# Optimization experiments

Measured on AMD Instinct MI355X. Metric: run time of the kernel, lower is better.

Reference implementation:

```python
import jax
import jax.numpy as jnp
from jax import lax

D_MODEL = 1024
BATCH = 2
SEQ = 8192
DEPTH = 2

GRID_W = 64
CTX_LEN = 256
N_MOD = 9
D_FF = ((8 * D_MODEL // 3 + 127) // 128) * 128
EPS = 1e-6

N_GROUPS = 4
GROUP_W = D_MODEL // N_GROUPS
MIX_W = N_GROUPS * GROUP_W

CONV_K = 31
LN_EPS = 1e-5
LRU_BLOCKS = 4
LRU_CONV_K = 4
LRU_C = 8.0
RWKV_HEAD = 64
RWKV_HEADS = GROUP_W // RWKV_HEAD
DECAY_LORA = 64
AAA_LORA = 64
GATE_LORA = 128
GN_EPS = 64e-5
QK_NOPE = 64
QK_ROPE = 32
V_HEAD = 64
MLA_HEADS = GROUP_W // V_HEAD
Q_LORA = 256
KV_LORA = 128
ROPE_BASE = 10000.0
Q_BLOCK = 128
SM_SCALE = (QK_NOPE + QK_ROPE) ** -0.5

A_COLS = 2 * GROUP_W
B_COLS = 2 * GROUP_W
C_COLS = 3 * GROUP_W + DECAY_LORA + AAA_LORA + GATE_LORA
D_COLS = Q_LORA + KV_LORA + QK_ROPE
IN_COLS = A_COLS + B_COLS + C_COLS + D_COLS
IN_SPLITS = (A_COLS, A_COLS + B_COLS, A_COLS + B_COLS + C_COLS)
RWKV_SPLITS = (GROUP_W, 2 * GROUP_W, 3 * GROUP_W, 3 * GROUP_W + DECAY_LORA,
               3 * GROUP_W + DECAY_LORA + AAA_LORA)


def rms_norm(x, gain=None):
    xf = x.astype(jnp.float32)
    y = xf * lax.rsqrt(jnp.mean(xf * xf, axis=-1, keepdims=True) + EPS)
    if gain is not None:
        y = y * gain.astype(jnp.float32)
    return y.astype(x.dtype)


def layer_norm(x, gain, bias):
    xf = x.astype(jnp.float32)
    mu = jnp.mean(xf, axis=-1, keepdims=True)
    var = jnp.mean(jnp.square(xf - mu), axis=-1, keepdims=True)
    y = (xf - mu) * lax.rsqrt(var + LN_EPS)
    return (y * gain.astype(jnp.float32) + bias.astype(jnp.float32)).astype(x.dtype)


def group_norm_heads(y, gain, bias):
    yf = y.astype(jnp.float32)
    mu = jnp.mean(yf, axis=-1, keepdims=True)
    var = jnp.mean(jnp.square(yf - mu), axis=-1, keepdims=True)
    yn = (yf - mu) * lax.rsqrt(var + GN_EPS)
    g = gain.astype(jnp.float32).reshape(RWKV_HEADS, RWKV_HEAD)
    b = bias.astype(jnp.float32).reshape(RWKV_HEADS, RWKV_HEAD)
    return (yn * g + b).astype(y.dtype)


def l2_normalize(t):
    tf = t.astype(jnp.float32)
    return (tf * lax.rsqrt(jnp.maximum(jnp.sum(tf * tf, axis=-1, keepdims=True), 1e-24))).astype(t.dtype)


def modulate(x, shift, scale):
    return rms_norm(x) * (1 + scale) + shift


def swiglu(h, w13, w2):
    gate, up = jnp.split(h @ w13, 2, axis=-1)
    return (jax.nn.silu(gate) * up) @ w2


def depthwise_conv(x, w, b, pad_left, pad_right):
    y = lax.conv_general_dilated(
        x, w[:, None, :].astype(x.dtype), window_strides=(1,),
        padding=((pad_left, pad_right),), dimension_numbers=('NWC', 'WIO', 'NWC'),
        feature_group_count=x.shape[-1])
    return y + b


def token_shift(u, mu_prev, mu_next):
    zero = jnp.zeros_like(u[:, :1])
    prev = jnp.concatenate([zero, u[:, :-1]], axis=1)
    nxt = jnp.concatenate([u[:, 1:], zero], axis=1)
    return u + mu_prev * (prev - u) + mu_next * (nxt - u)


def linear_scan(a, b, h0, reverse):
    def combine(e1, e2):
        a1, b1 = e1
        a2, b2 = e2
        return a1 * a2, a2 * b1 + b2
    a_cum, h = lax.associative_scan(combine, (a, b), reverse=reverse, axis=1)
    return h + a_cum * h0[:, None, :]


def wkv7_scan(r, decay, k, v, kk, b, s0, reverse):
    def step(s, inp):
        r_t, w_t, k_t, v_t, kk_t, b_t = inp
        sa = jnp.einsum('bhvk,bhk->bhv', s, kk_t)
        s = s * w_t[:, :, None, :] - sa[..., None] * b_t[:, :, None, :] + v_t[..., None] * k_t[:, :, None, :]
        return s, jnp.einsum('bhvk,bhk->bhv', s, r_t)
    xs = tuple(jnp.moveaxis(t, 1, 0) for t in (r, decay, k, v, kk, b))
    s_final, ys = lax.scan(step, s0, xs, reverse=reverse)
    return jnp.moveaxis(ys, 0, 1), s_final


def axial_rope_tables(t_len, dtype):
    t = jnp.arange(t_len, dtype=jnp.int32)
    rows = (t // GRID_W).astype(jnp.float32)
    cols = (t % GRID_W).astype(jnp.float32)
    n_freq = QK_ROPE // 4
    inv_freq = ROPE_BASE ** (-jnp.arange(n_freq, dtype=jnp.float32) / n_freq)
    ang = jnp.stack([rows[:, None] * inv_freq, cols[:, None] * inv_freq], axis=1)
    ang = jnp.concatenate([ang, ang], axis=-1).reshape(t_len, QK_ROPE)
    return jnp.cos(ang).astype(dtype), jnp.sin(ang).astype(dtype)


def apply_rope(x, cos, sin):
    xs = x.reshape(x.shape[:-1] + (2, 2, QK_ROPE // 4))
    rot = jnp.stack([-xs[..., 1, :], xs[..., 0, :]], axis=-2).reshape(x.shape)
    return x * cos + rot * sin


def conformer_conv(u, dw_w, dw_b, ln_g, ln_b):
    val, gate = jnp.split(u, 2, axis=-1)
    z = val * jax.nn.sigmoid(gate)
    z = depthwise_conv(z, dw_w, dw_b, CONV_K // 2, CONV_K // 2)
    return jax.nn.silu(layer_norm(z, ln_g, ln_b))


def rglru_mixer(u, uc, need_ctx_out, conv_w, conv_b, w_a, b_a, w_x, b_x, lam):
    pad_l = LRU_CONV_K // 2
    pad_r = LRU_CONV_K - 1 - pad_l

    def prepare(v):
        xb, gb = jnp.split(v, 2, axis=-1)
        return depthwise_conv(xb, conv_w, conv_b, pad_l, pad_r), gb

    def gates(xv, d):
        xh = xv.reshape(xv.shape[:-1] + (LRU_BLOCKS, GROUP_W // LRU_BLOCKS))
        r = jax.nn.sigmoid(jnp.einsum('bthi,hij->bthj', xh, w_a[d]).reshape(xv.shape) + b_a[d])
        i = jax.nn.sigmoid(jnp.einsum('bthi,hij->bthj', xh, w_x[d]).reshape(xv.shape) + b_x[d])
        log_a = -LRU_C * r * jax.nn.softplus(-lam[d])
        return jnp.exp(log_a), jnp.sqrt(-jnp.expm1(2 * log_a)) * (i * xv)

    xl, gl = prepare(u)
    xc, gc = prepare(uc)
    outs_l, outs_c = [], []
    for d, rev in ((0, False), (1, True)):
        a_c, b_c = gates(xc, d)
        h_c = linear_scan(a_c, b_c, jnp.zeros_like(xc[:, 0]), rev)
        h_final = h_c[:, 0] if rev else h_c[:, -1]
        a_l, b_l = gates(xl, d)
        outs_l.append(linear_scan(a_l, b_l, h_final, rev))
        outs_c.append(h_c)
    y_l = (outs_l[0] + outs_l[1]) * jax.nn.gelu(gl)
    y_c = (outs_c[0] + outs_c[1]) * jax.nn.gelu(gc) if need_ctx_out else None
    return y_l, y_c


def rwkv7_mixer(u, uc, need_ctx_out, mu_prev, mu_next, w0, w_up, a0, a_up, g_up,
                k_k, k_a, r_k, gn_g, gn_b):
    def heads(t):
        return t.reshape(t.shape[:-1] + (RWKV_HEADS, RWKV_HEAD))

    def prepare(v):
        v = token_shift(v, mu_prev, mu_next)
        r, k, val, wd, ad, gd = jnp.split(v, RWKV_SPLITS, axis=-1)
        return heads(r), k, heads(val), jnp.tanh(wd), ad, gd, l2_normalize(heads(k * k_k))

    def run(p, d, reverse, s0):
        r, k, v, wd, ad, _, kk = p
        decay = jnp.exp(-jnp.exp(-jax.nn.softplus(-(w0[d] + wd @ w_up[d])) - 0.5))
        a = jax.nn.sigmoid(a0[d] + ad @ a_up[d])
        k_d = heads(k * (1 + (a - 1) * k_a))
        y, s = wkv7_scan(r, heads(decay), k_d, v, kk, kk * heads(a), s0, reverse)
        bonus = jnp.sum(r * k_d * r_k, axis=-1, keepdims=True) * v
        return y, bonus, s

    def readout(p, ys, bonuses):
        g = jax.nn.sigmoid(p[5]) @ g_up
        o = group_norm_heads(ys[0] + ys[1], gn_g, gn_b) + bonuses[0] + bonuses[1]
        return o.reshape(o.shape[:-2] + (GROUP_W,)) * g

    p_l = prepare(u)
    p_c = prepare(uc)
    s0 = jnp.zeros((u.shape[0], RWKV_HEADS, RWKV_HEAD, RWKV_HEAD), u.dtype)
    ys_l, bs_l, ys_c, bs_c = [], [], [], []
    for d, rev in ((0, False), (1, True)):
        y_c, b_c, s_c = run(p_c, d, rev, s0)
        y_l, b_l, _ = run(p_l, d, rev, s_c)
        ys_l.append(y_l)
        bs_l.append(b_l)
        ys_c.append(y_c)
        bs_c.append(b_c)
    out_l = readout(p_l, ys_l, bs_l)
    out_c = readout(p_c, ys_c, bs_c) if need_ctx_out else None
    return out_l, out_c


def mla_mixer(u, uc, need_ctx_out, q_norm, w_uq, kv_norm, w_ukv, cos, sin):
    def queries(v):
        cq = v[..., :Q_LORA]
        return (rms_norm(cq, q_norm) @ w_uq).reshape(v.shape[:2] + (MLA_HEADS, QK_NOPE + QK_ROPE))

    def keys_values(v):
        ckv = v[..., Q_LORA:Q_LORA + KV_LORA]
        k_rope = v[..., Q_LORA + KV_LORA:]
        kv = (rms_norm(ckv, kv_norm) @ w_ukv).reshape(v.shape[:2] + (MLA_HEADS, QK_NOPE + V_HEAD))
        return kv[..., :QK_NOPE], kv[..., QK_NOPE:], k_rope

    def assemble_k(k_nope, k_rope):
        k_rope = jnp.broadcast_to(k_rope[:, :, None, :], k_nope.shape[:-1] + (QK_ROPE,))
        return jnp.concatenate([k_nope, k_rope], axis=-1)

    def attend(q, k, v):
        s = jnp.einsum('bqhd,bkhd->bhqk', q, k, preferred_element_type=jnp.float32) * SM_SCALE
        p = jax.nn.softmax(s, axis=-1).astype(v.dtype)
        return jnp.einsum('bhqk,bkhd->bqhd', p, v)

    q = queries(u)
    q = jnp.concatenate([q[..., :QK_NOPE],
                         apply_rope(q[..., QK_NOPE:], cos[:, None, :], sin[:, None, :])], axis=-1)
    k_nope, v, k_rope = keys_values(u)
    k = assemble_k(k_nope, apply_rope(k_rope, cos, sin))
    k_nope_c, v_c, k_rope_c = keys_values(uc)
    k_c = assemble_k(k_nope_c, k_rope_c)
    k_all = jnp.concatenate([k, k_c], axis=1)
    v_all = jnp.concatenate([v, v_c], axis=1)
    bsz, t_len = q.shape[0], q.shape[1]
    q_blocks = jnp.moveaxis(q.reshape(bsz, t_len // Q_BLOCK, Q_BLOCK, MLA_HEADS, QK_NOPE + QK_ROPE), 1, 0)
    o = lax.map(lambda qb: attend(qb, k_all, v_all), q_blocks)
    o = jnp.moveaxis(o, 0, 1).reshape(bsz, t_len, MLA_HEADS * V_HEAD)
    o_c = None
    if need_ctx_out:
        o_c = attend(queries(uc), k_c, v_c).reshape(bsz, uc.shape[1], MLA_HEADS * V_HEAD)
    return o, o_c


def setup_inputs(seed: int = 0) -> dict:
    key = jax.random.key(seed)
    keys = list(jax.random.split(key, 48))

    def nrm(shape, scale):
        return jax.random.normal(keys.pop(), shape, jnp.float32) * scale

# ... rest of the reference not shown
```

## Files before the change

kernel.hip:

```cpp
#include <hip/hip_runtime.h>
#include <hip/hip_cooperative_groups.h>
#include <cstdio>
#include <cstdint>
namespace cg = cooperative_groups;
namespace pg8 {
#define PG8_LAS __attribute__((address_space(3)))
typedef unsigned short bf16_t;
typedef short bf16x8 __attribute__((ext_vector_type(8)));
typedef float f32x4 __attribute__((ext_vector_type(4)));
typedef unsigned u32x4 __attribute__((ext_vector_type(4)));
constexpr int BM = 256, BK = 64, HALF = 128, HTB = HALF * BK * 2  , STAGE_BYTES = 8 * HTB, NXCD = 8, WGM = 8;

__host__ __device__ __forceinline__ int lds_byte(int r, int c) { const int st = (r >> 4) * 2 + (c >> 5), rr = r & 15, cc = c & 31, ob = rr * 64 + cc * 2; return st * 1024 + (ob ^ (((ob >> 9) & 1) << 5)); }
__host__ __device__ __forceinline__ void stage_rc(int b, int& R, int& C) { const int st = b / 1024, sb = b % 1024, swz = sb ^ (((sb >> 9) & 1) << 5); R = (st >> 1) * 16 + swz / 64; C = (st & 1) * 32 + (swz % 64) / 2; }
__host__ __device__ __forceinline__ int perm32(int rho) { const int n = rho >> 4, i = rho & 15; return 8 * (i >> 2) + 4 * n + (i & 3); }

struct Unit { int pm, pn; };
struct Gemm { const bf16_t* A; const bf16_t* Bt; int M, N, K; };

struct StaticOrder {
    int nM, nN, nwg, G, c;
    __host__ __device__ void init(int M, int N, int G_, int c_) { nM = M / BM; nN = N / BM; nwg = nM * nN; G = G_; c = c_; }
    __host__ __device__ bool next(int i, Unit& u) const {
        const long L = (long)i * G + c; if (L >= nwg) return false;
// ... 541 lines not shown
    constexpr int KSTR = 104, VSTR = 72, KBUF = 64 * KSTR, VBUF = 64 * VSTR;
    bf16* Ks = (bf16*)lds;
    bf16* Vs = (bf16*)lds + 2 * KBUF;
    const int qw = q0 + wave * 32;
    bf16x8 qf[2][3];
#pragma unroll
    for (int qt = 0; qt < 2; ++qt)
#pragma unroll
        for (int ks = 0; ks < 3; ++ks) qf[qt][ks] = *(const bf16x8*)(QB + ((size_t)bh * TT + qw + qt * 16 + fr) * 96 + ks * 32 + fq * 8);
    float mrun[2] = {-1e30f, -1e30f}, lrun[2] = {0.f, 0.f};
    f32x4 o[4][2];
#pragma unroll
    for (int dt = 0; dt < 4; ++dt)
#pragma unroll
        for (int qt = 0; qt < 2; ++qt) o[dt][qt] = (f32x4){0.f, 0.f, 0.f, 0.f};
    const v4u* kg = (const v4u*)(KB + ((size_t)bh * TT + key_lo) * 96);
    const bf16* vg = VT + ((size_t)bh * 64 + (tid >> 3)) * TT + key_lo + (tid & 7) * 8;
    const int kc0 = tid, kc1 = 512 + tid;
    const int ko0 = (kc0 / 12) * KSTR + (kc0 % 12) * 8, ko1 = (kc1 / 12) * KSTR + (kc1 % 12) * 8, vo = (tid >> 3) * VSTR + (tid & 7) * 8;
    v4u rk0, rk1 = {0u, 0u, 0u, 0u}, rv;
    rk0 = kg[kc0]; if (tid < 256) rk1 = kg[kc1]; rv = *(const v4u*)vg;
    *(v4u*)(Ks + ko0) = rk0; if (tid < 256) *(v4u*)(Ks + ko1) = rk1; *(v4u*)(Vs + vo) = rv;
    __syncthreads();
    for (int kt = 0; kt < nkt; ++kt) {
        const int cur = kt & 1;
        if (kt + 1 < nkt) { const v4u* kn = kg + (size_t)(kt + 1) * 768; rk0 = kn[kc0]; if (tid < 256) rk1 = kn[kc1]; rv = *(const v4u*)(vg + (kt + 1) * 64); }
        const bf16* kb = Ks + cur * KBUF; const bf16* vb = Vs + cur * VBUF;
        f32x4 st[4][2];
#pragma unroll
        for (int k4 = 0; k4 < 4; ++k4) {
            st[k4][0] = (f32x4){0.f, 0.f, 0.f, 0.f}; st[k4][1] = st[k4][0];
#pragma unroll
            for (int ks = 0; ks < 3; ++ks) { const bf16x8 kf = *(const bf16x8*)(kb + (k4 * 16 + fr) * KSTR + ks * 32 + fq * 8);
                st[k4][0] = __builtin_amdgcn_mfma_f32_16x16x32_bf16(kf, qf[0][ks], st[k4][0], 0, 0, 0);
                st[k4][1] = __builtin_amdgcn_mfma_f32_16x16x32_bf16(kf, qf[1][ks], st[k4][1], 0, 0, 0); }
        }
        bf16x8 pb[2][2];
#pragma unroll
        for (int qt = 0; qt < 2; ++qt) {
            float mx = st[0][qt][0];
#pragma unroll
            for (int k4 = 0; k4 < 4; ++k4)
#pragma unroll
                for (int j = 0; j < 4; ++j) mx = fmaxf(mx, st[k4][qt][j]);
            mx = fmaxf(mx, __shfl_xor(mx, 16)); mx = fmaxf(mx, __shfl_xor(mx, 32));
            const float mn = fmaxf(mrun[qt], mx), alpha = __builtin_amdgcn_exp2f(mrun[qt] - mn); mrun[qt] = mn;
            float ls = 0.f;
#pragma unroll
            for (int k4 = 0; k4 < 4; ++k4)
#pragma unroll
                for (int j = 0; j < 4; ++j) { const float p = __builtin_amdgcn_exp2f(st[k4][qt][j] - mn); st[k4][qt][j] = p; ls += p; }
            lrun[qt] = lrun[qt] * alpha + ls;
#pragma unroll
            for (int dt = 0; dt < 4; ++dt) o[dt][qt] *= alpha;
#pragma unroll
            for (int u = 0; u < 2; ++u) { v4u w;
                w.x = pg8::cvt_pk_bf16(st[2 * u][qt][0], st[2 * u][qt][1]); w.y = pg8::cvt_pk_bf16(st[2 * u][qt][2], st[2 * u][qt][3]);
                w.z = pg8::cvt_pk_bf16(st[2 * u + 1][qt][0], st[2 * u + 1][qt][1]); w.w = pg8::cvt_pk_bf16(st[2 * u + 1][qt][2], st[2 * u + 1][qt][3]);
                pb[u][qt] = __builtin_bit_cast(bf16x8, w); }
        }
#pragma unroll
        for (int dt = 0; dt < 4; ++dt)
#pragma unroll
            for (int u = 0; u < 2; ++u) {
                const v2u lo = *(const v2u*)(vb + (dt * 16 + fr) * VSTR + 32 * u + 4 * fq), hi = *(const v2u*)(vb + (dt * 16 + fr) * VSTR + 32 * u + 16 + 4 * fq);
                v4u vw; vw.x = lo.x; vw.y = lo.y; vw.z = hi.x; vw.w = hi.y;
                const bf16x8 va = __builtin_bit_cast(bf16x8, vw);
                o[dt][0] = __builtin_amdgcn_mfma_f32_16x16x32_bf16(va, pb[u][0], o[dt][0], 0, 0, 0);
                o[dt][1] = __builtin_amdgcn_mfma_f32_16x16x32_bf16(va, pb[u][1], o[dt][1], 0, 0, 0);
            }
        if (kt + 1 < nkt) { const int nb = cur ^ 1; *(v4u*)(Ks + nb * KBUF + ko0) = rk0; if (tid < 256) *(v4u*)(Ks + nb * KBUF + ko1) = rk1; *(v4u*)(Vs + nb * VBUF + vo) = rv; }
        __syncthreads();
    }
#pragma unroll
    for (int qt = 0; qt < 2; ++qt) {
        float lt = lrun[qt]; lt += __shfl_xor(lt, 16); lt += __shfl_xor(lt, 32);
        const float inv = 1.f / lt;
        const int q = qw + qt * 16 + fr;
        const size_t row = q < TLEN ? (size_t)b * TLEN + q : (size_t)NLAT + b * CTXL + (q - TLEN);
#pragma unroll
        for (int dt = 0; dt < 4; ++dt) { const f32x4 v = o[dt][qt] * inv; v2u w; w.x = pk2(v[0], v[1]); w.y = pk2(v[2], v[3]);
            *(v2u*)(Y + row * DM + 768 + h * 64 + dt * 16 + fq * 4) = w; }
    }
}
__device__ __forceinline__ void lru_prefix(int bd, int tid) {
    unsigned char* ws = karg_ws();
    if (tid >= 256) return;
    const int ch = tid, b = bd >> 1, d = bd & 1;
    const float* __restrict__ SA = (const float*)(ws + M_SEGA); const float* __restrict__ SB = (const float*)(ws + M_SEGB); float* __restrict__ H0 = (float*)(ws + M_H0);
    const int ctile0 = 512 + b * 8, ltile0 = b * 256;
#define LRU_TILE(i_) ((i_) < 8 ? ctile0 + (d ? 7 - (i_) : (i_)) : ltile0 + (d ? 255 - ((i_) - 8) : ((i_) - 8)))
    float hst = 0.f;
    float ca[24], cb[24], na[24], nb[24];
#pragma unroll
    for (int k = 0; k < 24; ++k) { const size_t o = (size_t)(LRU_TILE(k) * 2 + d) * 256 + ch; ca[k] = SA[o]; cb[k] = SB[o]; }
    for (int i0 = 0; i0 < 264; i0 += 24) {
        if (i0 + 24 < 264) {
#pragma unroll
            for (int k = 0; k < 24; ++k) { const size_t o = (size_t)(LRU_TILE(i0 + 24 + k) * 2 + d) * 256 + ch; na[k] = SA[o]; nb[k] = SB[o]; } }
        float hv[24];
#pragma unroll
        for (int k = 0; k < 24; ++k) { hv[k] = hst; hst = ca[k] * hst + cb[k]; }
#pragma unroll
        for (int k = 0; k < 24; ++k) H0[(size_t)(LRU_TILE(i0 + k) * 2 + d) * 256 + ch] = hv[k];
#pragma unroll
        for (int k = 0; k < 24; ++k) { ca[k] = na[k]; cb[k] = nb[k]; }
    }
#undef LRU_TILE
}
__device__ __forceinline__ void lru_rescan(const Args& a, int l, unsigned char* lds, int tile, int tid) {
    unsigned char* ws = karg_ws();
    const int ch = tid & 255, d = tid >> 8;
    const int row0 = tile * 32;
    float hst = ((const float*)(ws + M_H0))[(size_t)(tile * 2 + d) * 256 + ch];
    const float lam = IN(22)[(l * 2 + d) * 256 + ch];
    const float cch = -8.f * log1pf(__expf(-lam));
    const bf16* LR = (const bf16*)(ws + M_LR0 + (size_t)d * A8); const bf16* LIX = (const bf16*)(ws + M_LIX0 + (size_t)d * A8);
    float* hs = (float*)lds;
#pragma unroll 16
    for (int tt = 0; tt < 32; ++tt) { const int t = d ? 31 - tt : tt; const size_t o = (size_t)(row0 + t) * 256 + ch;
        const float al = __expf(cch * bf2f(LR[o])); const float bb = sqrtf(fmaxf(1.f - al * al, 0.f)) * bf2f(LIX[o]);
        hst = al * hst + bb; hs[(d * 32 + t) * 256 + ch] = hst; }
    __syncthreads();
    const bf16* U = (const bf16*)(ws + OFF_HU); bf16* Y = (bf16*)(ws + OFF_XMY);
#pragma unroll 8
    for (int tt = 0; tt < 16; ++tt) { const int t = d * 16 + tt;
        const float y = (hs[t * 256 + ch] + hs[(32 + t) * 256 + ch]) * geluf_(bf2f(U[(size_t)(row0 + t) * UC + 768 + ch]));
        Y[(size_t)(row0 + t) * DM + 256 + ch] = (bf16)f2bf(y); }
    __syncthreads();
}
__device__ __forceinline__ void phase_m2(const Args& a, int l, unsigned char* lds, int G, int bid, int tid) {
    unsigned char* ws = karg_ws();
    const bf16* QB = (const bf16*)(ws + M_QB); const bf16* KB = (const bf16*)(ws + M_KB); const bf16* VT = (const bf16*)(ws + M_VT);
    bf16* Y = (bf16*)(ws + OFF_XMY);
    const int nunits = (l == 0) ? 264 : 256;
    for (int u = bid; u < nunits; u += G) {
        if (u < 256) attn_unit(lds, QB, KB, VT, Y, u >> 7, (u >> 5) & 3, (u & 31) * 256, 0, 132, tid);
        else attn_unit(lds, QB, KB, VT, Y, (u - 256) >> 2, (u - 256) & 3, TLEN, TLEN, 4, tid);
    }
    if (bid >= G - 4) lru_prefix(bid - (G - 4), tid);
}

__device__ __forceinline__ void phase_m3(const Args& a, int l, unsigned char* lds, int G, int bid, int tid) {
    unsigned char* ws = karg_ws();
    const bf16* U = (const bf16*)(ws + OFF_HU);
    const int lane = tid & 63, ch = tid & 255, part = tid >> 8;
    const float* mup = IN(23) + l * 1024; const float* mun = IN(24) + l * 1024;
    bf16* RR = (bf16*)(ws + M_RR); bf16* KKo = (bf16*)(ws + M_KK); bf16* VV = (bf16*)(ws + M_VV); bf16* GC = (bf16*)(ws + M_GC);
    float* kl = (float*)lds;
    float* kkn = (float*)(lds + 32768);
    bf16* twb = (bf16*)(lds + 65536);
    bf16* tab = (bf16*)(lds + 70144);
    bf16* tgb = (bf16*)(lds + 74752);
    for (int tile = bid; tile < NTILE; tile += G) {
        const TileInfo ti = tile_info(tile);
        const int row0 = tile * 32;
        lru_rescan(a, l, lds, tile, ltid());
        {
            const int tid2 = ltid(); const int chunk = tid2 & 127, tg8 = tid2 >> 7, c0 = chunk * 8;
            const bf16* ub = U + (size_t)row0 * UC + 1024 + c0;
            v4u rw[10];
#pragma unroll
            for (int q = 0; q < 10; ++q) { const int tl = tg8 * 8 + q - 1; const int t = ti.t0 + tl;
                rw[q] = (t >= 0 && t < ti.seqlen) ? *(const v4u*)(ub + (ptrdiff_t)tl * UC) : (v4u){0u, 0u, 0u, 0u}; }
            const f32x4 mp0 = *(const f32x4*)(mup + c0), mp1 = *(const f32x4*)(mup + c0 + 4), mn0 = *(const f32x4*)(mun + c0), mn1 = *(const f32x4*)(mun + c0 + 4);
            const float mp[8] = {mp0[0], mp0[1], mp0[2], mp0[3], mp1[0], mp1[1], mp1[2], mp1[3]}, mn[8] = {mn0[0], mn0[1], mn0[2], mn0[3], mn1[0], mn1[1], mn1[2], mn1[3]};
#pragma unroll
            for (int q = 0; q < 8; ++q) { const int tl = tg8 * 8 + q; float ts[8];
#pragma unroll
                for (int e = 0; e < 8; ++e) { const unsigned wm = rw[q][e >> 1], w0 = rw[q + 1][e >> 1], wn = rw[q + 2][e >> 1];
                    const float um = (e & 1) ? __uint_as_float(wm & 0xffff0000u) : __uint_as_float(wm << 16);
                    const float u0 = (e & 1) ? __uint_as_float(w0 & 0xffff0000u) : __uint_as_float(w0 << 16);
                    const float un = (e & 1) ? __uint_as_float(wn & 0xffff0000u) : __uint_as_float(wn << 16);
                    ts[e] = u0 + mp[e] * (um - u0) + mn[e] * (un - u0); }
                if (chunk >= 32 && chunk < 64) { float* kp = kl + tl * 256 + (c0 - 256); *(f32x4*)kp = (f32x4){ts[0], ts[1], ts[2], ts[3]}; *(f32x4*)(kp + 4) = (f32x4){ts[4], ts[5], ts[6], ts[7]}; }
                else {
                    if (chunk >= 96 && chunk < 104) {
#pragma unroll
                        for (int e = 0; e < 8; ++e) ts[e] = tanhf_(ts[e]); }
                    if (chunk >= 112) {
#pragma unroll
                        for (int e = 0; e < 8; ++e) ts[e] = sigm(ts[e]); }
                    v4u o; o.x = pk2(ts[0], ts[1]); o.y = pk2(ts[2], ts[3]); o.z = pk2(ts[4], ts[5]); o.w = pk2(ts[6], ts[7]);
                    if (chunk < 32) *(v4u*)(RR + (size_t)(row0 + tl) * 256 + c0) = o;
                    else if (chunk < 96) *(v4u*)(VV + (size_t)(row0 + tl) * 256 + (c0 - 512)) = o;
                    else if (chunk < 104) *(v4u*)(twb + tl * 72 + (c0 - 768)) = o;
                    else if (chunk < 112) *(v4u*)(tab + tl * 72 + (c0 - 832)) = o;
                    else *(v4u*)(tgb + tl * 136 + (c0 - 896)) = o; }
            }
        }
        __syncthreads();
        {
            const int tid2 = ltid(); const int ch = tid2 & 255, pt = tid2 >> 8; const float kkc = IN(30)[l * 256 + ch];
#pragma unroll 4
            for (int q = 0; q < 16; ++q) { const int t = pt * 16 + q; const float kr = kl[t * 256 + ch] * kkc; const float nrm = wave_sum(kr * kr);
                const float kk = kr * rsqrtf(fmaxf(nrm, 1e-24f)); kkn[t * 256 + ch] = kk; KKo[(size_t)(row0 + t) * 256 + ch] = (bf16)f2bf(kk); }
        }
        __syncthreads();
        {
            const int tid2 = ltid(); const int ln = tid2 & 63, wv = __builtin_amdgcn_readfirstlane(tid2 >> 6), fr = ln & 15, fq = ln >> 4;
            const bf16* WUPt = (const bf16*)(ws + W_WUP); const bf16* AUPt = (const bf16*)(ws + W_AUP); const bf16* GUPt = (const bf16*)(ws + W_GUP);
            bf16x8 aw[2][2], aa[2][2];
#pragma unroll
            for (int mt = 0; mt < 2; ++mt)
#pragma unroll
                for (int ks = 0; ks < 2; ++ks) { aw[mt][ks] = *(const bf16x8*)(twb + (mt * 16 + fr) * 72 + ks * 32 + fq * 8); aa[mt][ks] = *(const bf16x8*)(tab + (mt * 16 + fr) * 72 + ks * 32 + fq * 8); }
#pragma unroll 1
            for (int dn = 0; dn < 4; ++dn) { const int d = dn >> 1, nt = wv * 2 + (dn & 1), ch = nt * 16 + fr;
                f32x4 cw[2], ca[2];
#pragma unroll
                for (int mt = 0; mt < 2; ++mt) { cw[mt] = (f32x4){0.f, 0.f, 0.f, 0.f}; ca[mt] = cw[mt]; }
#pragma unroll
                for (int ks = 0; ks < 2; ++ks) { const bf16x8 bw = *(const bf16x8*)(WUPt + ((size_t)d * 256 + ch) * 64 + ks * 32 + fq * 8), ba = *(const bf16x8*)(AUPt + ((size_t)d * 256 + ch) * 64 + ks * 32 + fq * 8);
#pragma unroll
                    for (int mt = 0; mt < 2; ++mt) { cw[mt] = __builtin_amdgcn_mfma_f32_16x16x32_bf16(aw[mt][ks], bw, cw[mt], 0, 0, 0); ca[mt] = __builtin_amdgcn_mfma_f32_16x16x32_bf16(aa[mt][ks], ba, ca[mt], 0, 0, 0); } }
                const float w0 = IN(25)[(l * 2 + d) * 256 + ch], a0 = IN(27)[(l * 2 + d) * 256 + ch], kac = IN(31)[l * 256 + ch];
                float* WW = (float*)(ws + M_WW) + (size_t)d * NR * 256; bf16* BB = (bf16*)(ws + M_BB + (size_t)d * A8); bf16* KD = (bf16*)(ws + M_KD + (size_t)d * A8);
#pragma unroll
                for (int mt = 0; mt < 2; ++mt)
#pragma unroll
                    for (int j = 0; j < 4; ++j) { const int t = mt * 16 + fq * 4 + j; const size_t o = (size_t)(row0 + t) * 256 + ch;
                        const float e = sigm(w0 + cw[mt][j]) * 0.6065306597126334f;
                        const float av = sigm(a0 + ca[mt][j]);
                        WW[o] = __expf(-e);
                        KD[o] = (bf16)f2bf(kl[t * 256 + ch] * (1.f + (av - 1.f) * kac));
                        BB[o] = (bf16)f2bf(kkn[t * 256 + ch] * av); }
            }
#pragma unroll 1
            for (int nl = 0; nl < 2; ++nl) { const int ch = (wv * 2 + nl) * 16 + fr;
                f32x4 cg[2] = {(f32x4){0.f, 0.f, 0.f, 0.f}, (f32x4){0.f, 0.f, 0.f, 0.f}};
#pragma unroll
                for (int ks = 0; ks < 4; ++ks) { const bf16x8 bg = *(const bf16x8*)(GUPt + (size_t)ch * 128 + ks * 32 + fq * 8);
#pragma unroll
                    for (int mt = 0; mt < 2; ++mt) { const bf16x8 ag = *(const bf16x8*)(tgb + (mt * 16 + fr) * 136 + ks * 32 + fq * 8); cg[mt] = __builtin_amdgcn_mfma_f32_16x16x32_bf16(ag, bg, cg[mt], 0, 0, 0); } }
#pragma unroll
                for (int mt = 0; mt < 2; ++mt)
#pragma unroll
                    for (int j = 0; j < 4; ++j) GC[(size_t)(row0 + mt * 16 + fq * 4 + j) * 256 + ch] = (bf16)f2bf(cg[mt][j]);
            }
        }
        __syncthreads();
    }
}

typedef const unsigned cu32;
typedef const float cf32;
__device__ __forceinline__ int chain_row(int b, int d, int tau) {
    return tau < CTXL ? (NLAT + b * CTXL + (d ? CTXL - 1 - tau : tau)) : (b * TLEN + (d ? TLEN - 1 - (tau - CTXL) : (tau - CTXL)));
}
template <int MODE>
__device__ __forceinline__ void rwkv_steps(float (&S)[64], int b, int h, int d, int tau0, int n, unsigned char* ws, int lane, float* wl) {
    const bf16* KKp = (const bf16*)(ws + M_KK); const bf16* RRp = (const bf16*)(ws + M_RR); const bf16* VVp = (const bf16*)(ws + M_VV);
    const float* WWp = (const float*)(ws + M_WW) + (size_t)d * NR * 256; const bf16* BBp = (const bf16*)(ws + M_BB + (size_t)d * A8); const bf16* KDp = (const bf16*)(ws + M_KD + (size_t)d * A8);
    float* YS = (float*)(ws + M_YS) + (size_t)d * NR * 256;
    float pk, pw, pb, pkd = 0.f, pr = 0.f, pv = 0.f; size_t poff;
#define RWKV_LOAD(s_) do { poff = (size_t)chain_row(b, d, tau0 + (s_)) * 256 + h * 64 + lane; pk = bf2f(KKp[poff]); pw = WWp[poff]; pb = bf2f(BBp[poff]); \
        if (MODE != 1) { pkd = bf2f(KDp[poff]); pv = bf2f(VVp[poff]); } if (MODE == 2) pr = bf2f(RRp[poff]); } while (0)
    RWKV_LOAD(0);
    for (int s = 0; s < n; ++s) {
        float* buf = wl + (s & 1) * 320;
        buf[lane] = pk; buf[64 + lane] = pw; buf[128 + lane] = pb;
        if (MODE != 1) buf[192 + lane] = pkd;
        if (MODE == 2) buf[256 + lane] = pr;
        const float vv = pv; const size_t yoff = poff;
        if (s + 1 < n) RWKV_LOAD(s + 1);
        float sa0 = 0.f, sa1 = 0.f, sa2 = 0.f, sa3 = 0.f;
#pragma unroll
        for (int i = 0; i < 64; i += 4) { const f32x4 k4 = *(const f32x4*)(buf + i);
            sa0 += S[i] * k4[0]; sa1 += S[i + 1] * k4[1]; sa2 += S[i + 2] * k4[2]; sa3 += S[i + 3] * k4[3]; }
        const float nsa = -((sa0 + sa1) + (sa2 + sa3));
        float y0 = 0.f, y1 = 0.f, y2 = 0.f, y3 = 0.f;
#pragma unroll
        for (int i = 0; i < 64; i += 4) { const f32x4 w4 = *(const f32x4*)(buf + 64 + i), b4 = *(const f32x4*)(buf + 128 + i);
            f32x4 t = nsa * b4;
            if (MODE != 1) { const f32x4 kd4 = *(const f32x4*)(buf + 192 + i); t += vv * kd4; }
            S[i] = S[i] * w4[0] + t[0]; S[i + 1] = S[i + 1] * w4[1] + t[1]; S[i + 2] = S[i + 2] * w4[2] + t[2]; S[i + 3] = S[i + 3] * w4[3] + t[3];
            if (MODE == 2) { const f32x4 r4 = *(const f32x4*)(buf + 256 + i); y0 += S[i] * r4[0]; y1 += S[i + 1] * r4[1]; y2 += S[i + 2] * r4[2]; y3 += S[i + 3] * r4[3]; } }
        if (MODE == 2) YS[yoff] = (y0 + y1) + (y2 + y3);
    }
#undef RWKV_LOAD
}
typedef float f32x2 __attribute__((ext_vector_type(2)));
__device__ __forceinline__ void rwkv_pass1(f32x2 (&SL)[32], f32x2 (&SI)[32], int b, int h, int d, int tau0, int n, unsigned char* ws, int lane, float* wl) {
    const bf16* KKp = (const bf16*)(ws + M_KK); const bf16* VVp = (const bf16*)(ws + M_VV); const bf16* RRp = (const bf16*)(ws + M_RR);
    const float* WWp = (const float*)(ws + M_WW) + (size_t)d * NR * 256; const bf16* BBp = (const bf16*)(ws + M_BB + (size_t)d * A8); const bf16* KDp = (const bf16*)(ws + M_KD + (size_t)d * A8);
    float* YS = (float*)(ws + M_YS) + (size_t)d * NR * 256; float* PR = (float*)(ws + M_PR) + (size_t)d * NR * 256;
    float pk, pw, pb, pkd, pv, pr; size_t poff;
#define RWKV_LOAD(s_) do { poff = (size_t)chain_row(b, d, tau0 + (s_)) * 256 + h * 64 + lane; pk = bf2f(KKp[poff]); pw = WWp[poff]; pb = bf2f(BBp[poff]); pkd = bf2f(KDp[poff]); pv = bf2f(VVp[poff]); pr = bf2f(RRp[poff]); } while (0)
    RWKV_LOAD(0);
    for (int s = 0; s < n; ++s) {
        float* buf = wl + (s & 1) * 320;
        buf[lane] = pk; buf[64 + lane] = pw; buf[128 + lane] = pb; buf[192 + lane] = pkd; buf[256 + lane] = pr;
        const float vv = pv; const size_t yoff = poff;
        if (s + 1 < n) RWKV_LOAD(s + 1);
        f32x2 aL0 = {0.f, 0.f}, aL1 = aL0, aI0 = aL0, aI1 = aL0;
#pragma unroll
        for (int q = 0; q < 16; ++q) { const f32x4 k4 = *(const f32x4*)(buf + 4 * q);
            aL0 += SL[2 * q] * k4.lo; aL1 += SL[2 * q + 1] * k4.hi; aI0 += SI[2 * q] * k4.lo; aI1 += SI[2 * q + 1] * k4.hi; }
        const f32x2 tL = aL0 + aL1, tI = aI0 + aI1;
        const float nsl = -(tL.x + tL.y), nsi = -(tI.x + tI.y);
        f32x2 yL0 = {0.f, 0.f}, yL1 = yL0, yI0 = yL0, yI1 = yL0;
#pragma unroll
        for (int q = 0; q < 16; ++q) {
            const f32x4 w4 = *(const f32x4*)(buf + 64 + 4 * q), b4 = *(const f32x4*)(buf + 128 + 4 * q), kd4 = *(const f32x4*)(buf + 192 + 4 * q), r4 = *(const f32x4*)(buf + 256 + 4 * q);
            const f32x4 tl = nsl * b4 + vv * kd4, tiv = nsi * b4;
            SL[2 * q] = SL[2 * q] * w4.lo + tl.lo; SL[2 * q + 1] = SL[2 * q + 1] * w4.hi + tl.hi;
            SI[2 * q] = SI[2 * q] * w4.lo + tiv.lo; SI[2 * q + 1] = SI[2 * q + 1] * w4.hi + tiv.hi;
            yL0 += SL[2 * q] * r4.lo; yL1 += SL[2 * q + 1] * r4.hi; yI0 += SI[2 * q] * r4.lo; yI1 += SI[2 * q + 1] * r4.hi; }
        const f32x2 yl = yL0 + yL1, yp = yI0 + yI1;
        YS[yoff] = yl.x + yl.y; PR[yoff] = yp.x + yp.y;
    }
#undef RWKV_LOAD
}
__device__ __forceinline__ void phase_m4(const Args& a, unsigned char* lds, int G, int bid, int tid) {
    const int lane = tid & 63, wave = __builtin_amdgcn_readfirstlane(tid >> 6), half = wave >> 2, tk = wave & 3;
    unsigned char* ws = karg_ws(); float* PL = (float*)(ws + M_PL);
    float* wl = (float*)lds + wave * 320;
    float* xch = (float*)lds + 8 * 320 + tk * 1024;
    float* ych = xch + 512;
    const bf16* KKp = (const bf16*)(ws + M_KK); const bf16* VVp = (const bf16*)(ws + M_VV); const bf16* RRp = (const bf16*)(ws + M_RR);
    for (int task0 = bid * 4; task0 < 16 * NSEG; task0 += G * 4) {
        const int task = task0 + tk; const int seg = task & (NSEG - 1), chain = task >> 6;
        const int d = chain & 1, h = (chain >> 1) & 3, b = chain >> 3;
        const float* WWp = (const float*)(ws + M_WW) + (size_t)d * NR * 256; const bf16* BBp = (const bf16*)(ws + M_BB + (size_t)d * A8); const bf16* KDp = (const bf16*)(ws + M_KD + (size_t)d * A8);
        float* YS = (float*)(ws + M_YS) + (size_t)d * NR * 256; float* PR = (float*)(ws + M_PR) + (size_t)d * NR * 256;
        f32x2 SL[16], SI[16]; int ln = lane; asm volatile("" : "+v"(ln));
#pragma unroll
        for (int i = 0; i < 16; ++i) { SL[i] = (f32x2){0.f, 0.f}; SI[i] = (f32x2){(32 * half + 2 * i == ln) ? 1.f : 0.f, (32 * half + 2 * i + 1 == ln) ? 1.f : 0.f}; }
        const int tau0 = seg * SEGLEN, cidx = h * 64 + 32 * half + (lane & 31);
        unsigned pp; float pw, pv; size_t rowoff, prevoff = 0;
        const int grp = lane >> 4, l15 = lane & 15, l31 = lane & 31;
        const unsigned* srcp = grp == 0 ? (const unsigned*)KKp : grp == 1 ? (const unsigned*)BBp : grp == 2 ? (const unsigned*)KDp : (const unsigned*)RRp;
#define M4_LOAD(s_) do { rowoff = (size_t)chain_row(b, d, tau0 + (s_)) * 256; pp = srcp[(rowoff + h * 64 + 32 * half) / 2 + l15]; \
            pw = (lane < 32) ? WWp[rowoff + cidx] : 0.f; pv = bf2f(VVp[rowoff + h * 64 + lane]); } while (0)
#define UNPK(u_) ((f32x2){__uint_as_float((u_) << 16), __uint_as_float((u_) & 0xffff0000u)})
        M4_LOAD(0);
        for (int s = 0; s < SEGLEN; ++s) {
            float* buf = wl + (s & 1) * 160; const unsigned* bufu = (const unsigned*)buf;
            ((unsigned*)buf)[lane] = pp; if (lane < 32) buf[64 + l31] = pw;
            const float vv = pv; const size_t yoff = rowoff + h * 64 + lane;
            if (s + 1 < SEGLEN) M4_LOAD(s + 1);
            f32x2 aL0 = {0.f, 0.f}, aL1 = aL0, aI0 = aL0, aI1 = aL0;
#pragma unroll
            for (int q = 0; q < 4; ++q) { const v4u k4 = *(const v4u*)(bufu + 4 * q);
                const f32x2 ka = UNPK(k4.x), kb = UNPK(k4.y), kc = UNPK(k4.z), kd_ = UNPK(k4.w);
                aL0 += SL[4 * q] * ka; aL1 += SL[4 * q + 1] * kb; aL0 += SL[4 * q + 2] * kc; aL1 += SL[4 * q + 3] * kd_;
                aI0 += SI[4 * q] * ka; aI1 += SI[4 * q + 1] * kb; aI0 += SI[4 * q + 2] * kc; aI1 += SI[4 * q + 3] * kd_; }
            const f32x2 tL = aL0 + aL1, tI = aI0 + aI1;
            float* xw = xch + (s & 1) * 256;
            xw[half * 128 + lane] = tL.x + tL.y; xw[half * 128 + 64 + lane] = tI.x + tI.y;
            __syncthreads();
            const float nsl = -(xw[lane] + xw[128 + lane]), nsi = -(xw[64 + lane] + xw[192 + lane]);
            if (s > 0) {
                const float* yr = ych + ((s - 1) & 1) * 256;
                if (half == 0) YS[prevoff] = yr[lane] + yr[128 + lane]; else PR[prevoff] = yr[64 + lane] + yr[192 + lane];
            }
            f32x2 yL0 = {0.f, 0.f}, yL1 = yL0, yI0 = yL0, yI1 = yL0;
#pragma unroll
            for (int q = 0; q < 4; ++q) {
                const f32x4 wa = *(const f32x4*)(buf + 64 + 8 * q), wb = *(const f32x4*)(buf + 68 + 8 * q);
                const v4u b4 = *(const v4u*)(bufu + 16 + 4 * q), d4 = *(const v4u*)(bufu + 32 + 4 * q), r4 = *(const v4u*)(bufu + 48 + 4 * q);
                const f32x2 w2[4] = {wa.lo, wa.hi, wb.lo, wb.hi};
                const unsigned bu[4] = {b4.x, b4.y, b4.z, b4.w}, du[4] = {d4.x, d4.y, d4.z, d4.w}, ru[4] = {r4.x, r4.y, r4.z, r4.w};
#pragma unroll
                for (int e = 0; e < 4; ++e) { const int j = 4 * q + e; const f32x2 b2 = UNPK(bu[e]), k2 = UNPK(du[e]), r2 = UNPK(ru[e]);
                    const f32x2 tl = nsl * b2 + vv * k2, tiv = nsi * b2;
                    SL[j] = SL[j] * w2[e] + tl; SI[j] = SI[j] * w2[e] + tiv;
                    if (e & 1) { yL1 += SL[j] * r2; yI1 += SI[j] * r2; } else { yL0 += SL[j] * r2; yI0 += SI[j] * r2; } }
            }
            const f32x2 yl = yL0 + yL1, yp = yI0 + yI1;
            float* yw = ych + (s & 1) * 256;
            yw[half * 128 + lane] = yl.x + yl.y; yw[half * 128 + 64 + lane] = yp.x + yp.y;
            prevoff = yoff;
        }
#undef M4_LOAD
#undef UNPK
        __syncthreads();
        { const float* yr = ych + ((SEGLEN - 1) & 1) * 256;
          if (half == 0) YS[prevoff] = yr[lane] + yr[128 + lane]; else PR[prevoff] = yr[64 + lane] + yr[192 + lane]; }
        float* o = PL + (((size_t)(chain * NSEG + seg) * 2) * 64 + lane) * 64 + 32 * half;
#pragma unroll
        for (int i = 0; i < 16; i += 2) { *(f32x4*)(o + 2 * i) = (f32x4){SL[i].x, SL[i].y, SL[i + 1].x, SL[i + 1].y}; *(f32x4*)(o + 4096 + 2 * i) = (f32x4){SI[i].x, SI[i].y, SI[i + 1].x, SI[i + 1].y}; }
        __syncthreads();
    }
}
__device__ __forceinline__ void phase_m5(const Args& a, unsigned char* lds, int G, int bid, int tid) {
    unsigned char* ws = karg_ws(); const float* PL = (const float*)(ws + M_PL); float* SI = (float*)(ws + M_SINIT);
    float* Sx = (float*)lds;
    const int lane = tid & 63, wv = __builtin_amdgcn_readfirstlane(tid >> 6), fr = lane & 15, fq = lane >> 4;
    const bool act = wv < 4;
    for (int u = bid; u < 64; u += G) {
        const int chain = u >> 2, row0 = (u & 3) * 16, col = (wv & 3) * 16 + fr;
        const float* Pg = PL + ((size_t)(chain * NSEG) * 2 + 1) * 4096; const float* Lg = PL + ((size_t)(chain * NSEG) * 2) * 4096;
        float* SIc = SI + (size_t)(chain * NSEG) * 4096;
        f32x4 cur = {0.f, 0.f, 0.f, 0.f}; f32x4 lv[3]; float pb[3][16];
#pragma unroll
        for (int q = 0; q < 3; ++q) { lv[q] = cur;
            if (act) { const float* Pn = Pg + (size_t)q * 8192; const float* Ln = Lg + (size_t)q * 8192;
#pragma unroll
                for (int ks = 0; ks < 16; ++ks) pb[q][ks] = Pn[(4 * ks + fq) * 64 + col];
#pragma unroll
                for (int j = 0; j < 4; ++j) lv[q][j] = Ln[(row0 + fq * 4 + j) * 64 + col]; } }
        for (int g0 = 0; g0 < NSEG - 1; g0 += 3) {
#pragma unroll
            for (int q = 0; q < 3; ++q) { const int g = g0 + q;
                if (act) {
#pragma unroll
                    for (int j = 0; j < 4; ++j) { SIc[(size_t)g * 4096 + (row0 + fq * 4 + j) * 64 + col] = cur[j]; Sx[(fq * 4 + j) * 68 + col] = cur[j]; }
                }
                __syncthreads();
                if (act) {
                    f32x4 acc = lv[q];
#pragma unroll
                    for (int ks = 0; ks < 16; ++ks) { const float av = Sx[fr * 68 + 4 * ks + fq]; acc = __builtin_amdgcn_mfma_f32_16x16x4f32(av, pb[q][ks], acc, 0, 0, 0); }
                    cur = acc;
                    if (g + 3 < NSEG - 1) { const float* Pn = Pg + (size_t)(g + 3) * 8192; const float* Ln = Lg + (size_t)(g + 3) * 8192;
#pragma unroll
                        for (int ks = 0; ks < 16; ++ks) pb[q][ks] = Pn[(4 * ks + fq) * 64 + col];
#pragma unroll
                        for (int j = 0; j < 4; ++j) lv[q][j] = Ln[(row0 + fq * 4 + j) * 64 + col]; }
                }
                __syncthreads();
            }
        }
        if (act) {
#pragma unroll
            for (int j = 0; j < 4; ++j) SIc[(size_t)(NSEG - 1) * 4096 + (row0 + fq * 4 + j) * 64 + col] = cur[j];
        }
    }
}
__device__ __forceinline__ void phase_m6(const Args& a, unsigned char* lds, int G, int bid, int tid) {
    const int lane = tid & 63, wave = __builtin_amdgcn_readfirstlane(tid >> 6);
    unsigned char* ws = karg_ws(); const float* SI = (const float*)(ws + M_SINIT);
    float* wl = (float*)lds + wave * 256;
    for (int task = bid * 8 + wave; task < 16 * (NSEG - 1); task += G * 8) {
        const int seg = 1 + task % (NSEG - 1), chain = task / (NSEG - 1);
        const int d = chain & 1, h = (chain >> 1) & 3, b = chain >> 3;
        float* YS = (float*)(ws + M_YS) + (size_t)d * NR * 256; const float* PR = (const float*)(ws + M_PR) + (size_t)d * NR * 256;
        f32x2 S0[32];
        const float* si = SI + ((size_t)(chain * NSEG + seg) * 64 + lane) * 64;
#pragma unroll
        for (int i = 0; i < 32; i += 2) { const f32x4 v = *(const f32x4*)(si + 2 * i); S0[i] = v.lo; S0[i + 1] = v.hi; }
        const int tau0 = seg * SEGLEN;
        size_t o0 = (size_t)chain_row(b, d, tau0) * 256 + h * 64 + lane, o1 = (size_t)chain_row(b, d, tau0 + 1) * 256 + h * 64 + lane;
        float p0 = PR[o0], p1 = PR[o1], y0 = YS[o0], y1 = YS[o1];
        for (int s = 0; s < SEGLEN; s += 2) {
            wl[lane] = p0; wl[64 + lane] = p1;
            const size_t c0 = o0, c1 = o1; const float yy0 = y0, yy1 = y1;
            if (s + 2 < SEGLEN) { o0 = (size_t)chain_row(b, d, tau0 + s + 2) * 256 + h * 64 + lane; o1 = (size_t)chain_row(b, d, tau0 + s + 3) * 256 + h * 64 + lane; p0 = PR[o0]; p1 = PR[o1]; y0 = YS[o0]; y1 = YS[o1]; }
            f32x2 a0 = {0.f, 0.f}, a1 = a0, b0 = a0, b1 = a0;
#pragma unroll
            for (int q = 0; q < 16; ++q) { const f32x4 u = *(const f32x4*)(wl + 4 * q), w = *(const f32x4*)(wl + 64 + 4 * q);
                a0 += S0[2 * q] * u.lo; a1 += S0[2 * q + 1] * u.hi; b0 += S0[2 * q] * w.lo; b1 += S0[2 * q + 1] * w.hi; }
            const f32x2 ta = a0 + a1, tb = b0 + b1;
            YS[c0] = yy0 + (ta.x + ta.y); YS[c1] = yy1 + (tb.x + tb.y);
            asm volatile("" ::: "memory");
        }
    }
}
__device__ __forceinline__ void phase_m7(const Args& a, int l, int gw, int NGW, int lane) {
    unsigned char* ws = karg_ws();
    const float* Y0 = (const float*)(ws + M_YS); const float* Y1 = Y0 + (size_t)NR * 256;
    const bf16* RR = (const bf16*)(ws + M_RR); const bf16* VV = (const bf16*)(ws + M_VV); const bf16* KD0 = (const bf16*)(ws + M_KD); const bf16* KD1 = (const bf16*)(ws + M_KD + A8);
    const bf16* GC = (const bf16*)(ws + M_GC); bf16* Y = (bf16*)(ws + OFF_XMY);
    for (int r = gw; r < NR; r += NGW) {
#pragma unroll
        for (int h = 0; h < 4; ++h) { const int c = h * 64 + lane; const size_t o = (size_t)r * 256 + c;
            const float ys = Y0[o] + Y1[o];
            const float mu = wave_sum(ys) * (1.f / 64.f); const float dv = ys - mu; const float var = wave_sum(dv * dv) * (1.f / 64.f);
            float ov = dv * rsqrtf(var + 64e-5f) * IN(33)[l * 256 + c] + IN(34)[l * 256 + c];
            const float rv = bf2f(RR[o]), rk = IN(32)[l * 256 + c], vv = bf2f(VV[o]);
            const float b0 = wave_sum(rv * bf2f(KD0[o]) * rk), b1 = wave_sum(rv * bf2f(KD1[o]) * rk);
            ov += (b0 + b1) * vv;
            Y[(size_t)r * DM + 512 + c] = (bf16)f2bf(ov * bf2f(GC[o])); }
    }
}

#define LAS __attribute__((address_space(3)))
#define XB_TMO      128
#define XB_XCNT(j)  (256  + 64 * (j))
#define XB_XSUB(j)  (1280 + 64 * (j))
#define XB_XGEN(j)  (2304 + 64 * (j))
#define XB_TOP      3328
#define XB_TOPGEN   3392
#define XCD_BAR_WORDS 3456
#define XB_SPIN_CAP (1u << 18)

__device__ __forceinline__ unsigned xb_ld(unsigned* p)              { return __hip_atomic_load(p, __ATOMIC_RELAXED, __HIP_MEMORY_SCOPE_AGENT); }
__device__ __forceinline__ unsigned xb_add(unsigned* p, unsigned v) { return __hip_atomic_fetch_add(p, v, __ATOMIC_RELAXED, __HIP_MEMORY_SCOPE_AGENT); }
__device__ __forceinline__ unsigned xb_xcc_id() { return (unsigned)__builtin_amdgcn_s_getreg((3 << 11) | 20) & 0xFu; }
#define XB_SPIN(cond, bar) do { unsigned _sp = 0; while (cond) { __builtin_amdgcn_s_sleep(1); \
    if ((++_sp & 255u) == 0u) { if (xb_ld(&(bar)[XB_TMO])) break; if (_sp > XB_SPIN_CAP) { atomicAdd(&(bar)[XB_TMO], 1u); break; } } } } while (0)

struct XcdBarrier {
    unsigned* bar; unsigned x;
    volatile LAS unsigned* st;
};

__device__ __forceinline__ XcdBarrier xcd_barrier_post(unsigned* bar, volatile LAS unsigned* st) {
    XcdBarrier b; b.bar = bar; b.x = xb_xcc_id(); b.st = st;
    if (threadIdx.x == 0) (void)xb_add(&bar[XB_XCNT(b.x)], 1u);
    return b;
}
__device__ __forceinline__ void xcd_barrier_complete(unsigned* bar, unsigned x, unsigned& nloc, unsigned& nx) {
    const unsigned G = gridDim.x * gridDim.y * gridDim.z;
    unsigned sum, cnt, mine, sp = 0u;
    for (;;) {
        sum = 0u; cnt = 0u; mine = 0u;
#pragma unroll
        for (unsigned j = 0; j < 16; ++j) { const unsigned c = xb_ld(&bar[XB_XCNT(j)]); sum += c; cnt += (c > 0u) ? 1u : 0u; mine = (j == x) ? c : mine; }
        if (sum == G) break;
        __builtin_amdgcn_s_sleep(1);
        if ((++sp & 255u) == 0u) { if (xb_ld(&bar[XB_TMO])) break; if (sp > XB_SPIN_CAP) { atomicAdd(&bar[XB_TMO], 1u); break; } }
    }
    nloc = mine > 0u ? mine : 1u; nx = cnt > 0u ? cnt : 1u;
}

__device__ __forceinline__ void xcd_barrier(const XcdBarrier& b) {
    asm volatile("s_waitcnt vmcnt(0)" ::: "memory");
    __syncthreads();
    if (threadIdx.x == 0) {
        unsigned* bar = b.bar;
        __builtin_amdgcn_s_waitcnt(0);
        unsigned nloc = b.st[0], nx = b.st[1];
        if (nloc == 0u) { xcd_barrier_complete(bar, b.x, nloc, nx); b.st[0] = nloc; b.st[1] = nx; }
        const unsigned old = xb_add(&bar[XB_XSUB(b.x)], 1u);
        const unsigned gen = old / nloc;
        if (old + 1u == (gen + 1u) * nloc) {
            __builtin_amdgcn_fence(__ATOMIC_RELEASE, "agent");
            asm volatile("s_waitcnt vmcnt(0)" ::: "memory");
            const unsigned og = xb_add(&bar[XB_TOP], 1u);
            const unsigned tg = og / nx;
            if (og + 1u == (tg + 1u) * nx) xb_add(&bar[XB_TOPGEN], 1u);
            else XB_SPIN(xb_ld(&bar[XB_TOPGEN]) == tg, bar);
            __builtin_amdgcn_fence(__ATOMIC_ACQUIRE, "agent");
            xb_add(&bar[XB_XGEN(b.x)], 1u);
            asm volatile("s_waitcnt vmcnt(0)" ::: "memory");
        } else {
            XB_SPIN(xb_ld(&bar[XB_XGEN(b.x)]) == gen, bar);
            __builtin_amdgcn_fence(__ATOMIC_ACQUIRE, "agent");
            asm volatile("s_waitcnt vmcnt(0)" ::: "memory");
        }
    }
    __syncthreads();
}

__global__ void __launch_bounds__(512, 2) mega(Args a) {
    extern __shared__ __attribute__((aligned(16))) unsigned char lds[];
    cg::grid_group grid = cg::this_grid();
    const int G = gridDim.x;
    PG8_LAS unsigned char* glds = (PG8_LAS unsigned char*)lds;
#define bid lbid()
#define tid ltid()
#define lane (ltid() & 63)
#define wave (__builtin_amdgcn_readfirstlane(ltid() >> 6))
#define gw (lbid() * 8 + __builtin_amdgcn_readfirstlane(ltid() >> 6))
#define NGW (G * 8)
    { volatile LAS unsigned* st0 = (volatile LAS unsigned*)((LAS unsigned char*)lds + 131072); if (threadIdx.x < 4) st0[threadIdx.x] = 0u; }
    __syncthreads();
    const XcdBarrier xbar = xcd_barrier_post((unsigned*)(karg_ws() + 229376), (volatile LAS unsigned*)((LAS unsigned char*)lds + 131072));
#define GSYNC() do { xcd_barrier(xbar); } while (0)

    phase_modgemv(a, (float*)lds, G, bid, tid);
    convert_weights(a, 0, (float*)(lds + 32768) + wave * (64 * 33), gw, NGW, lane, G, bid, tid);
    grid.sync();
#pragma clang loop unroll(full)
    for (int l = 0; l < 2; ++l) {
        if (l > 0) convert_weights(a, l, (float*)lds + wave * (64 * 33), gw, NGW, lane, G, bid, tid);
        phase_modulate(a, l, 0, gw, NGW, lane);
        GSYNC();
        for (int rp = 0; rp < REP_G1; ++rp)
        {
            unsigned char* ws = karg_ws(); float* outp = karg_out(); float* xctx = (float*)(ws + OFF_XCTX); bf16* XM = (bf16*)(ws + OFF_XMY); bf16* HU = (bf16*)(ws + OFF_HU); const float* modl = (const float*)(ws + OFF_MOD) + (size_t)l * 3 * 9216; (void)xctx; (void)XM; (void)HU; (void)modl; (void)outp;
            pg8::Gemm g{XM, (const bf16*)(ws + W_13A), NR, 2 * DFF, DM}; pg8::StaticOrder S; S.init(NR, 2 * DFF, G, bid);
            EpiSwiglu E{HU};
            pg8::gemm_phase<EpiSwiglu, pg8::StaticOrder, true, true>(glds, g, S, E);
        }
        GSYNC();
        {
            unsigned char* ws = karg_ws(); float* outp = karg_out(); float* xctx = (float*)(ws + OFF_XCTX); bf16* XM = (bf16*)(ws + OFF_XMY); bf16* HU = (bf16*)(ws + OFF_HU); const float* modl = (const float*)(ws + OFF_MOD) + (size_t)l * 3 * 9216; (void)xctx; (void)XM; (void)HU; (void)modl; (void)outp;
            pg8::Gemm g{HU, (const bf16*)(ws + W_2A), NR, DM, DFF}; pg8::StaticOrder S; S.init(NR, DM, G, bid);
            EpiResid E{outp, xctx, modl + 2 * 1024, 0.5f, l == 0 ? IN(0) : outp, l == 0 ? IN(2) : xctx};
            pg8::gemm_phase<EpiResid, pg8::StaticOrder, true, true>(glds, g, S, E);
        }
        GSYNC();
        phase_modulate(a, l, 1, gw, NGW, lane);
        GSYNC();
        {
            unsigned char* ws = karg_ws(); float* outp = karg_out(); float* xctx = (float*)(ws + OFF_XCTX); bf16* XM = (bf16*)(ws + OFF_XMY); bf16* HU = (bf16*)(ws + OFF_HU); const float* modl = (const float*)(ws + OFF_MOD) + (size_t)l * 3 * 9216; (void)xctx; (void)XM; (void)HU; (void)modl; (void)outp;
            pg8::Gemm g{XM, (const bf16*)(ws + W_IN), NR, UC, DM}; pg8::StaticOrder S; S.init(NR, UC, G, bid);
            EpiU E{HU, UC};
            pg8::gemm_phase<EpiU, pg8::StaticOrder, true, true>(glds, g, S, E);
        }
        GSYNC();
        for (int rp = 0; rp < REP_M1; ++rp) { phase_m1(a, l, lds, G, bid, tid);
        GSYNC(); }
        for (int rp = 0; rp < REP_M2; ++rp) { phase_m2(a, l, lds, G, bid, tid);
        GSYNC(); }
        for (int rp = 0; rp < REP_M3; ++rp) { phase_m3(a, l, lds, G, bid, tid);
        GSYNC(); }
        for (int rp = 0; rp < REP_SCAN; ++rp) { phase_m4(a, lds, G, bid, tid);
        GSYNC();
        phase_m5(a, lds, G, bid, tid);
        GSYNC();
        phase_m6(a, lds, G, bid, tid);
        GSYNC(); }
        phase_m7(a, l, gw, NGW, lane);
        GSYNC();
// ... 57 lines not shown
```

Baseline: 4.004 ms.

## Split tail tiles of RWKV prep phase across blocks and deepen state-correction prefetch

In phase m3 the tile loop becomes two passes. The first 512 tiles are strided over the grid as before. The remaining tail tiles go to the first 48 blocks, three blocks per tile, and each block does only one sub-task through a bitmask: the LRU rescan, the decay/a-gate for one direction, or the output gate. In layer 1 the rescan part is masked off. Phase m6 now prefetches four timesteps per iteration instead of two and processes them in pairs, to hide global-load latency. This adds per-tile mask branching and more registers, and it depends on the tail-tile count and the 48-block assumption being correct.

```diff
diff --git a/kernel.hip b/kernel.hip
--- a/kernel.hip
+++ b/kernel.hip
@@ -717,10 +717,13 @@
     bf16* twb = (bf16*)(lds + 65536);
     bf16* tab = (bf16*)(lds + 70144);
     bf16* tgb = (bf16*)(lds + 74752);
-    for (int tile = bid; tile < NTILE; tile += G) {
+    for (int pass = 0; pass < 2; ++pass)
+    for (int tile = (pass == 0 ? bid : (bid < 48 ? 512 + bid / 3 : NTILE)); tile < (pass == 0 ? 512 : NTILE); tile += (pass == 0 ? G : NTILE)) {
+        const int mask = pass == 0 ? 7 : ((1 << (bid % 3)) & (l == 1 ? 6 : 7));
         const TileInfo ti = tile_info(tile);
         const int row0 = tile * 32;
-        lru_rescan(a, l, lds, tile, ltid());
+        if (mask & 1) lru_rescan(a, l, lds, tile, ltid());
+        if (mask & 6) {
         {
             const int tid2 = ltid(); const int chunk = tid2 & 127, tg8 = tid2 >> 7, c0 = chunk * 8;
             const bf16* ub = U + (size_t)row0 * UC + 1024 + c0;
@@ -772,6 +775,7 @@
                 for (int ks = 0; ks < 2; ++ks) { aw[mt][ks] = *(const bf16x8*)(twb + (mt * 16 + fr) * 72 + ks * 32 + fq * 8); aa[mt][ks] = *(const bf16x8*)(tab + (mt * 16 + fr) * 72 + ks * 32 + fq * 8); }
 #pragma unroll 1
             for (int dn = 0; dn < 4; ++dn) { const int d = dn >> 1, nt = wv * 2 + (dn & 1), ch = nt * 16 + fr;
+                if (!((mask >> (1 + d)) & 1)) continue;
                 f32x4 cw[2], ca[2];
 #pragma unroll
                 for (int mt = 0; mt < 2; ++mt) { cw[mt] = (f32x4){0.f, 0.f, 0.f, 0.f}; ca[mt] = cw[mt]; }
@@ -793,6 +797,7 @@
             }
 #pragma unroll 1
             for (int nl = 0; nl < 2; ++nl) { const int ch = (wv * 2 + nl) * 16 + fr;
+                if (!(mask & 4)) continue;
                 f32x4 cg[2] = {(f32x4){0.f, 0.f, 0.f, 0.f}, (f32x4){0.f, 0.f, 0.f, 0.f}};
 #pragma unroll
                 for (int ks = 0; ks < 4; ++ks) { const bf16x8 bg = *(const bf16x8*)(GUPt + (size_t)ch * 128 + ks * 32 + fq * 8);
@@ -805,6 +810,7 @@
             }
         }
         __syncthreads();
+        }
     }
 }
 
@@ -1007,18 +1013,27 @@
 #pragma unroll
         for (int i = 0; i < 32; i += 2) { const f32x4 v = *(const f32x4*)(si + 2 * i); S0[i] = v.lo; S0[i + 1] = v.hi; }
         const int tau0 = seg * SEGLEN;
-        size_t o0 = (size_t)chain_row(b, d, tau0) * 256 + h * 64 + lane, o1 = (size_t)chain_row(b, d, tau0 + 1) * 256 + h * 64 + lane;
-        float p0 = PR[o0], p1 = PR[o1], y0 = YS[o0], y1 = YS[o1];
-        for (int s = 0; s < SEGLEN; s += 2) {
-            wl[lane] = p0; wl[64 + lane] = p1;
-            const size_t c0 = o0, c1 = o1; const float yy0 = y0, yy1 = y1;
-            if (s + 2 < SEGLEN) { o0 = (size_t)chain_row(b, d, tau0 + s + 2) * 256 + h * 64 + lane; o1 = (size_t)chain_row(b, d, tau0 + s + 3) * 256 + h * 64 + lane; p0 = PR[o0]; p1 = PR[o1]; y0 = YS[o0]; y1 = YS[o1]; }
-            f32x2 a0 = {0.f, 0.f}, a1 = a0, b0 = a0, b1 = a0;
-#pragma unroll
-            for (int q = 0; q < 16; ++q) { const f32x4 u = *(const f32x4*)(wl + 4 * q), w = *(const f32x4*)(wl + 64 + 4 * q);
-                a0 += S0[2 * q] * u.lo; a1 += S0[2 * q + 1] * u.hi; b0 += S0[2 * q] * w.lo; b1 += S0[2 * q + 1] * w.hi; }
-            const f32x2 ta = a0 + a1, tb = b0 + b1;
-            YS[c0] = yy0 + (ta.x + ta.y); YS[c1] = yy1 + (tb.x + tb.y);
+        size_t o[4]; float p[4], y[4];
+#pragma unroll
+        for (int k = 0; k < 4; ++k) { o[k] = (size_t)chain_row(b, d, tau0 + k) * 256 + h * 64 + lane; p[k] = PR[o[k]]; y[k] = YS[o[k]]; }
+        for (int s = 0; s < SEGLEN; s += 4) {
+            size_t c[4]; float yy[4];
+#pragma unroll
+            for (int k = 0; k < 4; ++k) { wl[k * 64 + lane] = p[k]; c[k] = o[k]; yy[k] = y[k]; }
+            if (s + 4 < SEGLEN) {
+#pragma unroll
+                for (int k = 0; k < 4; ++k) { o[k] = (size_t)chain_row(b, d, tau0 + s + 4 + k) * 256 + h * 64 + lane; p[k] = PR[o[k]]; y[k] = YS[o[k]]; } }
+#pragma unroll
+            for (int k = 0; k < 4; k += 2) {
+                f32x2 a0 = {0.f, 0.f}, a1 = a0, b0 = a0, b1 = a0;
+#pragma unroll
+                for (int q = 0; q < 16; ++q) { const f32x4 u = *(const f32x4*)(wl + k * 64 + 4 * q), w = *(const f32x4*)(wl + (k + 1) * 64 + 4 * q);
+                    a0 += S0[2 * q] * u.lo; a1 += S0[2 * q + 1] * u.hi; b0 += S0[2 * q] * w.lo; b1 += S0[2 * q + 1] * w.hi; }
+                const f32x2 ta = a0 + a1, tb = b0 + b1;
+                yy[k] += ta.x + ta.y; yy[k + 1] += tb.x + tb.y;
+            }
+#pragma unroll
+            for (int k = 0; k < 4; ++k) YS[c[k]] = yy[k];
             asm volatile("" ::: "memory");
         }
     }
```

Result: no change. 3.935 ms (-1.7%).
